# Kernel optimization log

Measured on AMD Instinct MI355X. Metric: run time of the kernel, lower is better.

## Reference

```python
"""Two-layer interleaved hybrid trunk for a chunk-causal streaming encoder.

Layer i uses token mixer (i mod 2):
  mixer 0: differential attention (Diff-Transformer) with rotary positions and a
           block-causal chunk mask (CHUNK = 64 frames),
  mixer 1: Conformer convolution module (pointwise+GLU -> causal depthwise conv
           width 31 -> LayerNorm over channels -> swish -> pointwise).
Every layer is followed by a dense SwiGLU FFN. Each sub-layer uses DeepNorm
post-normalisation: x <- LayerNorm(alpha * x + sublayer(x)).

Input  x: (BATCH, SEQ, D_MODEL) float32
Output  : (BATCH, SEQ, D_MODEL)
"""
import math
import jax, jax.numpy as jnp
from jax import lax

D_MODEL = 1024
BATCH = 4
SEQ = 8192
DEPTH = 2

CHUNK = 64
N_MIXERS = 2
N_ATTN_LAYERS = (DEPTH + 1) // 2
N_CONV_LAYERS = DEPTH // 2
N_HEADS = 8
HEAD_DIM = 64
V_DIM = 2 * HEAD_DIM
ROPE_THETA = 10000.0
Q_BLOCK = 128
CONV_WIDTH = 31
D_FF = -(-(8 * D_MODEL) // (3 * 256)) * 256
LN_EPS = 1e-5
DEEPNORM_ALPHA = (2.0 * DEPTH) ** 0.25
DEEPNORM_BETA = (8.0 * DEPTH) ** -0.25
MASK_VALUE = -1e30


def layer_norm(x, g, b):
    xf = x.astype(jnp.float32)
    mu = jnp.mean(xf, axis=-1, keepdims=True)
    var = jnp.mean(jnp.square(xf - mu), axis=-1, keepdims=True)
    y = (xf - mu) * lax.rsqrt(var + LN_EPS)
    return (y * g.astype(jnp.float32) + b.astype(jnp.float32)).astype(x.dtype)


def rms_norm(x, g):
    xf = x.astype(jnp.float32)
    y = xf * lax.rsqrt(jnp.mean(jnp.square(xf), axis=-1, keepdims=True) + LN_EPS)
    return (y * g.astype(jnp.float32)).astype(x.dtype)


def rope_tables(seq_len, dim):
    pos = jnp.arange(seq_len, dtype=jnp.float32)
    inv_freq = ROPE_THETA ** (-jnp.arange(0, dim, 2, dtype=jnp.float32) / dim)
    ang = pos[:, None] * inv_freq[None, :]
    return jnp.cos(ang), jnp.sin(ang)


def apply_rope(x, cos, sin):
    half = x.shape[-1] // 2
    x1, x2 = x[..., :half], x[..., half:]
    c = cos[None, :, None, None, :].astype(x.dtype)
    s = sin[None, :, None, None, :].astype(x.dtype)
    return jnp.concatenate([x1 * c - x2 * s, x2 * c + x1 * s], axis=-1)


def diff_attention(x, w_qkv, w_o, lq1, lk1, lq2, lk2, subln_g, lambda_init):
    B, S, D = x.shape
    n_blocks = S // Q_BLOCK
    qkv = x @ w_qkv
    q, k, v = jnp.split(qkv, 3, axis=-1)
    q = q.reshape(B, S, N_HEADS, 2, HEAD_DIM)
    k = k.reshape(B, S, N_HEADS, 2, HEAD_DIM)
    v = v.reshape(B, S, N_HEADS, V_DIM).transpose(0, 2, 1, 3)
    cos, sin = rope_tables(S, HEAD_DIM)
    q = apply_rope(q, cos, sin) * (HEAD_DIM ** -0.5)
    k = apply_rope(k, cos, sin)
    q = q.transpose(0, 2, 3, 1, 4)
    k = k.transpose(0, 2, 3, 1, 4)
    q_blocks = jnp.moveaxis(q.reshape(B, N_HEADS, 2, n_blocks, Q_BLOCK, HEAD_DIM), 3, 0)

    lam = (jnp.exp(jnp.sum(lq1.astype(jnp.float32) * lk1.astype(jnp.float32)))
           - jnp.exp(jnp.sum(lq2.astype(jnp.float32) * lk2.astype(jnp.float32)))
           + lambda_init)
    key_chunk = jnp.arange(S) // CHUNK

    def block_fn(args):
        qb, blk = args
        s = jnp.einsum('bhmqd,bhmkd->bhmqk', qb, k).astype(jnp.float32)
        q_chunk = (blk * Q_BLOCK + jnp.arange(Q_BLOCK)) // CHUNK
        mask = key_chunk[None, :] <= q_chunk[:, None]
        s = jnp.where(mask[None, None, None], s, MASK_VALUE)
        p = jax.nn.softmax(s, axis=-1)
        attn = p[:, :, 0] - lam * p[:, :, 1]
        return jnp.einsum('bhqk,bhkv->bhqv', attn.astype(v.dtype), v)

    out = lax.map(block_fn, (q_blocks, jnp.arange(n_blocks)))
    out = out.transpose(1, 0, 3, 2, 4).reshape(B, S, N_HEADS, V_DIM)
    out = rms_norm(out, subln_g) * (1.0 - lambda_init)
    return out.reshape(B, S, N_HEADS * V_DIM) @ w_o


def conformer_conv(x, w_pw1, b_pw1, w_dw, b_dw, ln_g, ln_b, w_pw2, b_pw2):
    D = x.shape[-1]
    h = x @ w_pw1 + b_pw1
    a, gate = jnp.split(h, 2, axis=-1)
    h = a * jax.nn.sigmoid(gate)
    h = jnp.pad(h, ((0, 0), (CONV_WIDTH - 1, 0), (0, 0)))
    h = lax.conv_general_dilated(
        h, w_dw[:, None, :].astype(h.dtype), window_strides=(1,), padding='VALID',
        dimension_numbers=('NWC', 'WIO', 'NWC'), feature_group_count=D) + b_dw
    h = layer_norm(h, ln_g, ln_b)
    h = jax.nn.silu(h)
    return h @ w_pw2 + b_pw2


def swiglu_ffn(x, w_gate, w_up, w_down):
    return (jax.nn.silu(x @ w_gate) * (x @ w_up)) @ w_down


def setup_inputs(seed: int = 0) -> dict:
    key = jax.random.key(seed)
    ks = jax.random.split(key, 24)
    D = D_MODEL
    nrm = lambda k, shape, scale: jax.random.normal(k, shape, jnp.float32) * scale
    return {
        "x": nrm(ks[0], (BATCH, SEQ, D), 1.0),
        "attn_w_qkv": nrm(ks[1], (N_ATTN_LAYERS, D, 3 * D), D ** -0.5),
        "attn_w_o": nrm(ks[2], (N_ATTN_LAYERS, N_HEADS * V_DIM, D), DEEPNORM_BETA * D ** -0.5),
        "attn_lambda_q1": nrm(ks[3], (N_ATTN_LAYERS, HEAD_DIM), 0.1),
        "attn_lambda_k1": nrm(ks[4], (N_ATTN_LAYERS, HEAD_DIM), 0.1),
        "attn_lambda_q2": nrm(ks[5], (N_ATTN_LAYERS, HEAD_DIM), 0.1),
        "attn_lambda_k2": nrm(ks[6], (N_ATTN_LAYERS, HEAD_DIM), 0.1),
        "attn_subln_g": 1.0 + nrm(ks[7], (N_ATTN_LAYERS, V_DIM), 0.02),
        "conv_w_pw1": nrm(ks[8], (N_CONV_LAYERS, D, 2 * D), D ** -0.5),
        "conv_b_pw1": nrm(ks[9], (N_CONV_LAYERS, 2 * D), 0.02),
        "conv_w_dw": nrm(ks[10], (N_CONV_LAYERS, CONV_WIDTH, D), CONV_WIDTH ** -0.5),
        "conv_b_dw": nrm(ks[11], (N_CONV_LAYERS, D), 0.02),
        "conv_ln_g": 1.0 + nrm(ks[12], (N_CONV_LAYERS, D), 0.02),
        "conv_ln_b": nrm(ks[13], (N_CONV_LAYERS, D), 0.02),
        "conv_w_pw2": nrm(ks[14], (N_CONV_LAYERS, D, D), DEEPNORM_BETA * D ** -0.5),
        "conv_b_pw2": nrm(ks[15], (N_CONV_LAYERS, D), 0.02),
        "ffn_w_gate": nrm(ks[16], (DEPTH, D, D_FF), D ** -0.5),
        "ffn_w_up": nrm(ks[17], (DEPTH, D, D_FF), D ** -0.5),
        "ffn_w_down": nrm(ks[18], (DEPTH, D_FF, D), DEEPNORM_BETA * D_FF ** -0.5),
        "ln_g": 1.0 + nrm(ks[19], (DEPTH, 2, D), 0.02),
        "ln_b": nrm(ks[20], (DEPTH, 2, D), 0.02),
    }


def reference(x, attn_w_qkv, attn_w_o, attn_lambda_q1, attn_lambda_k1, attn_lambda_q2,
              attn_lambda_k2, attn_subln_g, conv_w_pw1, conv_b_pw1, conv_w_dw, conv_b_dw,
              conv_ln_g, conv_ln_b, conv_w_pw2, conv_b_pw2, ffn_w_gate, ffn_w_up,
              ffn_w_down, ln_g, ln_b):
    for i in range(DEPTH):
        j = i // N_MIXERS
        if i % N_MIXERS == 0:
            lambda_init = 0.8 - 0.6 * math.exp(-0.3 * i)
            y = diff_attention(x, attn_w_qkv[j], attn_w_o[j], attn_lambda_q1[j],
                               attn_lambda_k1[j], attn_lambda_q2[j], attn_lambda_k2[j],
                               attn_subln_g[j], lambda_init)
        else:
            y = conformer_conv(x, conv_w_pw1[j], conv_b_pw1[j], conv_w_dw[j], conv_b_dw[j],
                               conv_ln_g[j], conv_ln_b[j], conv_w_pw2[j], conv_b_pw2[j])
        x = layer_norm(DEEPNORM_ALPHA * x + y, ln_g[i, 0], ln_b[i, 0])
        f = swiglu_ffn(x, ffn_w_gate[i], ffn_w_up[i], ffn_w_down[i])
        x = layer_norm(DEEPNORM_ALPHA * x + f, ln_g[i, 1], ln_b[i, 1])
    return x
```

## Files before the change

### kernel.hip

```cpp
#include <hip/hip_runtime.h>
#include <hip/hip_cooperative_groups.h>
#include <cstdio>
#include <cstdint>
namespace cg = cooperative_groups;
namespace pg8 {
#define PG8_LAS __attribute__((address_space(3)))
typedef unsigned short bf16_t;
typedef short bf16x8 __attribute__((ext_vector_type(8)));
typedef float f32x4 __attribute__((ext_vector_type(4)));
typedef unsigned u32x4 __attribute__((ext_vector_type(4)));
constexpr int BM = 256, BK = 64, HALF = 128, HTB = HALF * BK * 2  , STAGE_BYTES = 8 * HTB, NXCD = 8, WGM = 8;

__host__ __device__ __forceinline__ int lds_byte(int r, int c) { const int st = (r >> 4) * 2 + (c >> 5), rr = r & 15, cc = c & 31, ob = rr * 64 + cc * 2; return st * 1024 + (ob ^ (((ob >> 9) & 1) << 5)); }
__host__ __device__ __forceinline__ void stage_rc(int b, int& R, int& C) { const int st = b / 1024, sb = b % 1024, swz = sb ^ (((sb >> 9) & 1) << 5); R = (st >> 1) * 16 + swz / 64; C = (st & 1) * 32 + (swz % 64) / 2; }
__host__ __device__ __forceinline__ int perm32(int rho) { const int n = rho >> 4, i = rho & 15; return 8 * (i >> 2) + 4 * n + (i & 3); }

struct Unit { int pm, pn; };
struct Gemm { const bf16_t* A; const bf16_t* Bt; int M, N, K; };

struct StaticOrder {
    int nM, nN, nwg, G, c;
    __host__ __device__ void init(int M, int N, int G_, int c_) { nM = M / BM; nN = N / BM; nwg = nM * nN; G = G_; c = c_; }
    __host__ __device__ bool next(int i, Unit& u) const {
        const long L = (long)i * G + c; if (L >= nwg) return false;
// ... 114 lines not shown
};
template <int MODE> struct EpiResid {
    static constexpr bool PERM = false, AFTER_DRAIN = false;
    const float* xin; float* out; const float* st; const float* g; const float* b; const float* bias; float alpha;
    __device__ __forceinline__ void operator()(const f32x4 (&acc)[2][2][4][2], const Unit& u, int wr, int wc, int fr_in, int fq_in) const {
        int fr = fr_in, fq = fq_in; asm volatile("" : "+v"(fr), "+v"(fq));
        const int col0 = u.pn * BM + wc * 32 + 4 * fq;
#pragma unroll
        for (int bj = 0; bj < 2; ++bj)
#pragma unroll
            for (int n = 0; n < 2; ++n) { const int c = col0 + bj * HALF + n * 16;
                const f32x4 cv = bias ? *(const f32x4*)(bias + c) : (f32x4){0.f, 0.f, 0.f, 0.f};
                f32x4 gv = cv, bv = cv; if (MODE == 1) { gv = *(const f32x4*)(g + c); bv = *(const f32x4*)(b + c); }
#pragma unroll
                for (int ai = 0; ai < 2; ++ai)
#pragma unroll
                    for (int m = 0; m < 4; ++m) { const int row = u.pm * BM + ai * HALF + wr * 64 + m * 16 + fr; const size_t off = (size_t)row * 1024 + c;
                        f32x4 xv = *(const f32x4*)(xin + off);
                        if (MODE == 1) { const float mean = st[2 * row], rstd = st[2 * row + 1]; xv = (xv - mean) * rstd * gv + bv; }
                        *(f32x4*)(out + off) = xv * alpha + acc[ai][bj][m][n] + cv;
                        if (m & 1) asm volatile("" ::: "memory"); }
            }
    }
};

template <class Epi, class Sched, bool ALIGN_EPI = false, bool SP2 = false>
__device__ __forceinline__ void gemm_phase(PG8_LAS unsigned char* lds, const Gemm g, const Sched& S, const Epi& E) {
    int tid_l = threadIdx.x; asm volatile("" : "+v"(tid_l));
    const int tid = tid_l, wid = __builtin_amdgcn_readfirstlane(tid >> 6), lane = tid & 63, wr = wid >> 2, wc = wid & 3, fr = lane & 15, fq = lane >> 4;
    const int K = g.K, nt = K / BK;
    unsigned voffA[2], voffB[2];
#pragma unroll
    for (int i = 0; i < 2; ++i) { int R, C; stage_rc(tid * 16 + i * 8192, R, C); const int Rb = Epi::PERM ? ((R & ~31) + perm32(R & 31)) : R;
        voffA[i] = (unsigned)(R * K + C) * 2u; voffB[i] = (unsigned)(Rb * K + C) * 2u; }
    const size_t kstep = (size_t)(BK * 2);
    const size_t hstep = (size_t)HALF * K * 2;
    const size_t tstep = 2 * hstep;
    const unsigned ldsbase_ = (unsigned)(uintptr_t)lds;
    const unsigned ldsw = (unsigned)wid * 1024u;
    const int aoff = lds_byte(wr * 64 + fr, fq * 8), boff = lds_byte(wc * 32 + fr, fq * 8);
#define PG8_SA(b, h) (((b) * 2 + (h)) * HTB)
#define PG8_SB(b, h) ((4 + (b) * 2 + (h)) * HTB)
#define PG8_STAGE(bufoff, gbase, voff) do { _Pragma("unroll") for (int _i = 0; _i < 2; ++_i) \
        glds_s((const void*)(gbase), (voff)[_i], ldsbase_ + (unsigned)(bufoff) + ldsw + (unsigned)_i * 8192u); } while (0)
#define PG8_LDA(dst, b, h) do { _Pragma("unroll") for (int m = 0; m < 4; ++m) _Pragma("unroll") for (int k = 0; k < 2; ++k) dst[m][k] = *(const PG8_LAS bf16x8*)(lds + PG8_SA(b, h) + aoff + m * 2048 + k * 1024); } while (0)
#define PG8_LDB(dst, b, h) do { _Pragma("unroll") for (int n = 0; n < 2; ++n) _Pragma("unroll") for (int k = 0; k < 2; ++k) dst[n][k] = *(const PG8_LAS bf16x8*)(lds + PG8_SB(b, h) + boff + n * 2048 + k * 1024); } while (0)
#define PG8_MMA(ai, bj, At, Bt) do { __builtin_amdgcn_s_setprio(1); _Pragma("unroll") for (int m = 0; m < 4; ++m) _Pragma("unroll") for (int n = 0; n < 2; ++n) _Pragma("unroll") for (int k = 0; k < 2; ++k) \
        acc[ai][bj][m][n] = __builtin_amdgcn_mfma_f32_16x16x32_bf16(Bt[n][k], At[m][k], acc[ai][bj][m][n], 0, 0, 0); __builtin_amdgcn_s_setprio(0); } while (0)
#define PG8_WAIT_V(n) asm volatile("s_waitcnt vmcnt(" #n ")" ::: "memory")
#define PG8_WAIT_L(n) asm volatile("s_waitcnt lgkmcnt(" #n ")" ::: "memory")
#define PG8_BAR __builtin_amdgcn_s_barrier()
#define PG8_SCHED __builtin_amdgcn_sched_barrier(0)
    Unit cur, nxt; int ui = 0;
    if (!S.next(0, cur)) return;
    f32x4 acc[2][2][4][2];
#pragma unroll
    for (int a = 0; a < 2; ++a)
#pragma unroll
        for (int b = 0; b < 2; ++b)
#pragma unroll
            for (int m = 0; m < 4; ++m)
#pragma unroll
                for (int n = 0; n < 2; ++n) acc[a][b][m][n] = (f32x4){0.f, 0.f, 0.f, 0.f};
    bf16x8 At[4][2], B0[2][2], B1[2][2];
    const char* cA = (const char*)g.A + (size_t)cur.pm * tstep; const char* cB = (const char*)g.Bt + (size_t)cur.pn * tstep;
    S.a_ready(cur);
    if constexpr (SP2) {
        PG8_STAGE(PG8_SB(0, 0), cB, voffB); PG8_SCHED; PG8_STAGE(PG8_SB(0, 1), cB + hstep, voffB); PG8_SCHED; PG8_STAGE(PG8_SA(0, 0), cA, voffA); PG8_SCHED; PG8_STAGE(PG8_SA(0, 1), cA + hstep, voffA); PG8_SCHED;
        if (wr == 1) PG8_BAR;
        PG8_WAIT_V(2); PG8_BAR; PG8_SCHED;
        PG8_STAGE(PG8_SB(1, 0), cB + kstep, voffB); PG8_SCHED; PG8_STAGE(PG8_SA(1, 0), cA + kstep, voffA); PG8_SCHED; PG8_STAGE(PG8_SB(1, 1), cB + hstep + kstep, voffB); PG8_SCHED;
        PG8_WAIT_V(6); PG8_BAR; PG8_SCHED;
    } else {
        PG8_STAGE(PG8_SB(0, 0), cB, voffB); PG8_STAGE(PG8_SA(0, 0), cA, voffA); PG8_STAGE(PG8_SB(0, 1), cB + hstep, voffB); PG8_STAGE(PG8_SA(0, 1), cA + hstep, voffA);
        if (wr == 1) PG8_BAR;
        PG8_WAIT_V(4); PG8_BAR;
        PG8_STAGE(PG8_SB(1, 0), cB + kstep, voffB); PG8_STAGE(PG8_SA(1, 0), cA + kstep, voffA); PG8_STAGE(PG8_SB(1, 1), cB + hstep + kstep, voffB);
        PG8_WAIT_V(6); PG8_BAR;
    }
    for (;;) {
        const bool has_next = S.next(ui + 1, nxt);
        const char* nA = has_next ? (const char*)g.A + (size_t)nxt.pm * tstep : cA; const char* nB = has_next ? (const char*)g.Bt + (size_t)nxt.pn * tstep : cB;
        for (int t = 0; t < nt; t += 2) {
            const bool last = (t == nt - 2);
            const char* a1 = cA + (size_t)(t + 1) * kstep;
            const char* a2 = last ? nA : cA + (size_t)(t + 2) * kstep; const char* b2 = last ? nB : cB + (size_t)(t + 2) * kstep;
            const char* a3 = a2 + kstep; const char* b3 = b2 + kstep;
            if (last && has_next) S.a_ready(nxt);
            if constexpr (SP2) {
            PG8_LDB(B0, 0, 0); PG8_LDB(B1, 0, 1); PG8_SCHED; PG8_LDA(At, 0, 0); PG8_STAGE(PG8_SA(1, 1), a1 + hstep, voffA);
            PG8_WAIT_V(8); PG8_WAIT_L(0); PG8_BAR; PG8_MMA(0, 0, At, B0); PG8_MMA(0, 1, At, B1); PG8_BAR; PG8_SCHED;
            PG8_LDA(At, 0, 1); PG8_STAGE(PG8_SB(0, 0), b2, voffB); PG8_STAGE(PG8_SB(0, 1), b2 + hstep, voffB); PG8_STAGE(PG8_SA(0, 0), a2, voffA);
            PG8_WAIT_V(8); PG8_WAIT_L(0); PG8_BAR; PG8_MMA(1, 0, At, B0); PG8_MMA(1, 1, At, B1); PG8_BAR; PG8_SCHED;
            PG8_LDB(B0, 1, 0); PG8_LDB(B1, 1, 1); PG8_SCHED; PG8_LDA(At, 1, 0); PG8_STAGE(PG8_SA(0, 1), a2 + hstep, voffA);
            PG8_WAIT_V(8); PG8_WAIT_L(0); PG8_BAR; PG8_MMA(0, 0, At, B0); PG8_MMA(0, 1, At, B1); PG8_BAR; PG8_SCHED;
            PG8_LDA(At, 1, 1); PG8_STAGE(PG8_SB(1, 0), b3, voffB); PG8_STAGE(PG8_SB(1, 1), b3 + hstep, voffB); PG8_STAGE(PG8_SA(1, 0), a3, voffA);
            PG8_WAIT_V(8); PG8_WAIT_L(0); PG8_BAR; PG8_MMA(1, 0, At, B0); PG8_MMA(1, 1, At, B1); PG8_BAR; PG8_SCHED;
            } else {
            PG8_LDB(B0, 0, 0); PG8_SCHED; PG8_LDA(At, 0, 0); PG8_STAGE(PG8_SA(1, 1), a1 + hstep, voffA);
            PG8_WAIT_L(8); PG8_BAR; PG8_WAIT_L(0); PG8_MMA(0, 0, At, B0); PG8_BAR; PG8_SCHED;
            PG8_LDB(B1, 0, 1); PG8_STAGE(PG8_SB(0, 0), b2, voffB);
            PG8_BAR; PG8_WAIT_L(0); PG8_MMA(0, 1, At, B1); PG8_BAR;
            PG8_LDA(At, 0, 1); PG8_STAGE(PG8_SA(0, 0), a2, voffA);
            PG8_BAR; PG8_WAIT_L(0); PG8_MMA(1, 0, At, B0); PG8_BAR; PG8_SCHED;
            PG8_STAGE(PG8_SB(0, 1), b2 + hstep, voffB);
            PG8_WAIT_V(6); PG8_BAR; PG8_MMA(1, 1, At, B1); PG8_BAR;
            PG8_LDB(B0, 1, 0); PG8_SCHED; PG8_LDA(At, 1, 0); PG8_STAGE(PG8_SA(0, 1), a2 + hstep, voffA);
            PG8_WAIT_L(8); PG8_BAR; PG8_WAIT_L(0); PG8_MMA(0, 0, At, B0); PG8_BAR; PG8_SCHED;
            PG8_LDB(B1, 1, 1); PG8_STAGE(PG8_SB(1, 0), b3, voffB);
            PG8_BAR; PG8_WAIT_L(0); PG8_MMA(0, 1, At, B1); PG8_BAR;
            PG8_LDA(At, 1, 1); PG8_STAGE(PG8_SA(1, 0), a3, voffA);
            PG8_BAR; PG8_WAIT_L(0); PG8_MMA(1, 0, At, B0); PG8_BAR; PG8_SCHED;
            PG8_STAGE(PG8_SB(1, 1), b3 + hstep, voffB);
            PG8_WAIT_V(6); PG8_BAR; PG8_MMA(1, 1, At, B1); PG8_BAR;
            }
        }
        if constexpr (ALIGN_EPI) { if (wr == 0) PG8_BAR; }
        if constexpr (!Epi::AFTER_DRAIN) { E(acc, cur, wr, wc, fr, fq); S.done(cur); }
        if (!has_next) break;
#pragma unroll
        for (int a = 0; a < 2; ++a)
#pragma unroll
            for (int b = 0; b < 2; ++b)
#pragma unroll
                for (int m = 0; m < 4; ++m)
#pragma unroll
                    for (int n = 0; n < 2; ++n) acc[a][b][m][n] = (f32x4){0.f, 0.f, 0.f, 0.f};
        cur = nxt; cA = nA; cB = nB; ++ui;
        if constexpr (ALIGN_EPI) { if (wr == 1) PG8_BAR; }
    }
    PG8_WAIT_V(0);
    if constexpr (!ALIGN_EPI) { if (wr == 0) PG8_BAR; }
    PG8_BAR;
    if constexpr (Epi::AFTER_DRAIN) { E.fused(acc, cur, wr, wc, fr, fq, lds, wid, lane); S.done(cur); }
#undef PG8_SA
#undef PG8_SB
#undef PG8_STAGE
#undef PG8_LDA
#undef PG8_LDB
#undef PG8_MMA
#undef PG8_WAIT_V
#undef PG8_WAIT_L
#undef PG8_BAR
#undef PG8_SCHED
}
}

namespace att {
#define ALAS __attribute__((address_space(3)))
typedef unsigned short bf16_t;
typedef short bf16x8 __attribute__((ext_vector_type(8)));
typedef short s16x4 __attribute__((ext_vector_type(4)));
typedef short v4i16_t __attribute__((ext_vector_type(4)));
typedef float f32x16 __attribute__((ext_vector_type(16)));
typedef float f32x4 __attribute__((ext_vector_type(4)));
typedef unsigned u32x4 __attribute__((ext_vector_type(4)));
constexpr int SEQ = 8192, PITCH = 1024;
constexpr int KBYTES = 8192, VBYTES = 16384, BUFB = KBYTES + VBYTES, WSF_OFF = 2 * BUFB, STG_OFF = WSF_OFF + 8 * 64 * 4, LDS_BYTES = STG_OFF + 8 * 8192;
__device__ __forceinline__ int crow(int r, int hi) { return (r & 3) + 8 * (r >> 2) + 4 * hi; }
__device__ __forceinline__ unsigned f2bf(float f) { unsigned u = __builtin_bit_cast(unsigned, f); return (u + 0x7fffu + ((u >> 16) & 1u)) >> 16; }
__device__ __forceinline__ s16x4 vtr(const ALAS unsigned char* p) { return __builtin_bit_cast(s16x4, __builtin_amdgcn_ds_read_tr16_b64_v4i16((ALAS v4i16_t*)p)); }
__device__ __forceinline__ float swapsum(float v) { auto rr = __builtin_amdgcn_permlane32_swap(__float_as_uint(v), __float_as_uint(v), false, false); return __uint_as_float(rr[0]) + __uint_as_float(rr[1]); }
__device__ __forceinline__ float swapmax(float v) { auto rr = __builtin_amdgcn_permlane32_swap(__float_as_uint(v), __float_as_uint(v), false, false); return fmaxf(__uint_as_float(rr[0]), __uint_as_float(rr[1])); }
#define ATT_GLDS(g, l) __builtin_amdgcn_global_load_lds((const unsigned*)(g), (ALAS unsigned*)(l), 16, 0, 0)
#define ATT_LWAIT() asm volatile("s_waitcnt lgkmcnt(0)" ::: "memory")

__device__ __forceinline__ void attn_unit(int b, int h, int qb, const bf16_t* Q, const bf16_t* K, const bf16_t* V, bf16_t* O, float* scr, ALAS unsigned char* shm, float lam, float outscale, const float* subg) {
    int tid_l = threadIdx.x; asm volatile("" : "+v"(tid_l));
    const int tid = tid_l, lane = tid & 63, r32 = lane & 31, hi = lane >> 5; const int wid = __builtin_amdgcn_readfirstlane(tid >> 6);
    const size_t rowbase = (size_t)b * SEQ; const int q0 = qb * 256;
    const int NT = 4 * qb + 4, cw = 4 * qb + (wid >> 1);
    const unsigned shm0 = (unsigned)(uintptr_t)shm;
    ALAS float* wsf = (ALAS float*)(shm + WSF_OFF) + wid * 64;
    float* myscr = scr + ((((rowbase + q0) >> 5) + wid) * 8 + h) * 4096;
    f32x16 o[4];
    for (int m = 0; m < 2; ++m) {
        const bf16_t* Qw = Q + (rowbase + q0 + wid * 32) * PITCH + h * 128 + m * 64;
        const bf16_t* ksrc = K + rowbase * PITCH + h * 128 + m * 64 + wid * 8;
        const bf16_t* vsrc = V + (rowbase + 16 * (wid & 3)) * PITCH + h * 128 + (wid >> 2) * 32;
        const unsigned koff = (unsigned)lane * (PITCH * 2), voff = (unsigned)(lane >> 2) * (PITCH * 2) + (unsigned)(lane & 3) * 16u;
        bf16x8 qr[4];
#pragma unroll
        for (int d0 = 0; d0 < 4; ++d0) qr[d0] = *(const bf16x8*)(Qw + (size_t)r32 * PITCH + d0 * 16 + hi * 8);
        float mhat = -1e30f, l = 0.f;
#pragma unroll
        for (int d0 = 0; d0 < 4; ++d0)
#pragma unroll
            for (int r = 0; r < 16; ++r) o[d0][r] = 0.f;
#define ATT_DMA(t, bufoff) do { const size_t go_ = (size_t)(t) * 64 * PITCH; pg8::glds_s(ksrc + go_, koff, shm0 + (unsigned)(bufoff) + (unsigned)wid * 1024u); \
            pg8::glds_s(vsrc + go_, voff, shm0 + (unsigned)(bufoff) + KBYTES + (unsigned)wid * 1024u); pg8::glds_s(vsrc + go_ + 64, voff, shm0 + (unsigned)(bufoff) + KBYTES + (unsigned)(wid + 8) * 1024u); } while (0)
        ATT_DMA(0, 0);
        for (int j = 0; j < NT; ++j) {
            asm volatile("s_waitcnt vmcnt(0)" ::: "memory");
            __syncthreads();
            const int bo = (j & 1) * BUFB;
            if (j + 1 < NT) ATT_DMA(j + 1, BUFB - bo);
            if (j <= cw) {
                const ALAS unsigned char* kb = shm + bo + hi * 1024 + r32 * 16;
                f32x16 p0, p1;
#pragma unroll
                for (int r = 0; r < 16; ++r) { p0[r] = 0.f; p1[r] = 0.f; }
#pragma unroll
                for (int d0 = 0; d0 < 4; ++d0) {
                    const bf16x8 b0 = *(const ALAS bf16x8*)(kb + d0 * 2048), b1 = *(const ALAS bf16x8*)(kb + d0 * 2048 + 512);
                    p0 = __builtin_amdgcn_mfma_f32_32x32x16_bf16(b0, qr[d0], p0, 0, 0, 0);
                    p1 = __builtin_amdgcn_mfma_f32_32x32x16_bf16(b1, qr[d0], p1, 0, 0, 0);
                }
                float rm = fmaxf(p0[0], p1[0]);
#pragma unroll
                for (int r = 1; r < 16; ++r) rm = fmaxf(rm, fmaxf(p0[r], p1[r]));
                rm = swapmax(rm);
                if (__any(rm > mhat + 8.0f)) {
                    const float mnew = fmaxf(mhat, rm), f = __builtin_amdgcn_exp2f(mhat - mnew); mhat = mnew; l *= f;
                    ATT_LWAIT();
                    if (hi == 0) wsf[r32] = f;
                    ATT_LWAIT();
#pragma unroll
                    for (int r = 0; r < 16; ++r) { const float fr_ = wsf[crow(r, hi)];
#pragma unroll
                        for (int d0 = 0; d0 < 4; ++d0) o[d0][r] *= fr_; }
                    ATT_LWAIT();
                }
                float sacc = 0.f;
#pragma unroll
                for (int r = 0; r < 16; ++r) { p0[r] = __builtin_amdgcn_exp2f(p0[r] - mhat); p1[r] = __builtin_amdgcn_exp2f(p1[r] - mhat); sacc += p0[r] + p1[r]; }
                l += sacc;
                bf16x8 pw[4];
#pragma unroll
                for (int ks = 0; ks < 4; ++ks) { u32x4 w;
#pragma unroll
                    for (int i = 0; i < 4; ++i) { const int r = 8 * (ks & 1) + 2 * i; const float a = (ks < 2) ? p0[r] : p1[r], c = (ks < 2) ? p0[r + 1] : p1[r + 1]; w[i] = pg8::cvt_pk_bf16(a, c); }
                    pw[ks] = __builtin_bit_cast(bf16x8, w); }
                const ALAS unsigned char* vp = shm + bo + KBYTES + ((lane >> 4) & 1) * 32 + (lane & 3) * 8 + (4 * hi + ((lane & 15) >> 2)) * 64;
#pragma unroll
                for (int d0 = 0; d0 < 4; ++d0)
#pragma unroll
                    for (int ks = 0; ks < 4; ++ks) {
                        const s16x4 lo = vtr(vp + d0 * 4096 + ks * 1024), hh = vtr(vp + d0 * 4096 + ks * 1024 + 512);
                        const bf16x8 vf = (bf16x8){lo[0], lo[1], lo[2], lo[3], hh[0], hh[1], hh[2], hh[3]};
                        o[d0] = __builtin_amdgcn_mfma_f32_32x32x16_bf16(pw[ks], vf, o[d0], 0, 0, 0);
                    }
            }
        }
#undef ATT_DMA
        const float lt = swapsum(l);
        ATT_LWAIT();
        if (hi == 0) wsf[32 + r32] = 1.0f / lt;
        ATT_LWAIT();
        float rli[16];
#pragma unroll
        for (int r = 0; r < 16; ++r) rli[r] = wsf[32 + crow(r, hi)];
        ATT_LWAIT();
        float* sp = myscr + lane * 4; asm volatile("" : "+v"(sp));
        if (m == 0) {
#pragma unroll
            for (int d0 = 0; d0 < 4; ++d0) {
#pragma unroll
                for (int r4 = 0; r4 < 4; ++r4) { f32x4 v;
#pragma unroll
                    for (int i = 0; i < 4; ++i) v[i] = o[d0][4 * r4 + i] * rli[4 * r4 + i];
                    *(f32x4*)(sp + (d0 * 4 + r4) * 256) = v; }
                asm volatile("" ::: "memory"); }
        } else {
            float ss[16];
#pragma unroll
            for (int r = 0; r < 16; ++r) ss[r] = 0.f;
#pragma unroll
            for (int d0 = 0; d0 < 4; ++d0) {
#pragma unroll
                for (int r4 = 0; r4 < 4; ++r4) { const f32x4 v0 = *(const f32x4*)(sp + (d0 * 4 + r4) * 256);
#pragma unroll
                    for (int i = 0; i < 4; ++i) { const int r = 4 * r4 + i; const float v = v0[i] - lam * (o[d0][r] * rli[r]); o[d0][r] = v; ss[r] += v * v; } }
                asm volatile("" ::: "memory"); }
#pragma unroll
            for (int r = 0; r < 16; ++r) {
#pragma unroll
                for (int k = 1; k < 32; k <<= 1) ss[r] += __shfl_xor(ss[r], k);
                ss[r] = __builtin_amdgcn_rsqf(ss[r] * (1.0f / 128.0f) + 1e-5f) * outscale;
            }
            ALAS unsigned char* stw = shm + STG_OFF + wid * 8192;
            ALAS unsigned short* stg = (ALAS unsigned short*)stw + (4 * hi) * 128 + r32;
#pragma unroll
            for (int d0 = 0; d0 < 4; ++d0) { const float gg = subg[32 * d0 + r32];
#pragma unroll
                for (int r = 0; r < 16; ++r) stg[((r & 3) + 8 * (r >> 2)) * 128 + 32 * d0] = (unsigned short)f2bf(o[d0][r] * ss[r] * gg); }
            ATT_LWAIT();
            bf16_t* Ow = O + (rowbase + q0 + wid * 32 + (lane >> 4)) * PITCH + h * 128 + (lane & 15) * 8; asm volatile("" : "+v"(Ow));
#pragma unroll
            for (int i = 0; i < 8; ++i) { const u32x4 v = *(const ALAS u32x4*)(stw + i * 1024 + lane * 16); *(u32x4*)(Ow + (size_t)i * 4 * PITCH) = v; }
            ATT_LWAIT();
        }
    }
}
}

#ifndef PHMASK
#define PHMASK 0xFFFF
#endif
constexpr int NWAVES = 8;
constexpr int M = 32768, D = 1024, FF = 2816, SEQ = 8192;
constexpr float LN_EPS = 1e-5f;
constexpr float ALPHA = 1.4142135623730951f;
constexpr size_t MiB = 1u << 20;
constexpr size_t WS_ST = 1 * MiB;
constexpr size_t WS_TAB = 2 * MiB;
constexpr size_t WS_WQKV = 4 * MiB, WS_WO = 10 * MiB, WS_PW1 = 12 * MiB, WS_PW2 = 16 * MiB, WS_GU0 = 18 * MiB, WS_GU1 = 29 * MiB, WS_DN0 = 40 * MiB, WS_DN1 = 46 * MiB;
constexpr size_t WS_XN = 64 * MiB;
constexpr size_t WS_Q = 128 * MiB, WS_K = 192 * MiB, WS_V = 256 * MiB;
constexpr size_t WS_H = 128 * MiB;
constexpr size_t WS_G = 128 * MiB, WS_C = 192 * MiB;
constexpr size_t WS_Z = 320 * MiB;
constexpr size_t WS_END = 448 * MiB;
constexpr int LDS_BYTES = 147456;

#define LAS __attribute__((address_space(3)))
typedef unsigned short bf16;
typedef unsigned v4u __attribute__((ext_vector_type(4)));
typedef unsigned v2u __attribute__((ext_vector_type(2)));
typedef float f32x4 __attribute__((ext_vector_type(4)));
#define LDS_WAIT() asm volatile("s_waitcnt lgkmcnt(0)" ::: "memory")
__device__ __forceinline__ unsigned f2bf(float f) { unsigned u = __builtin_bit_cast(unsigned, f); return (u + 0x7fffu + ((u >> 16) & 1u)) >> 16; }
__device__ __forceinline__ unsigned pk2(float lo, float hi) { return f2bf(lo) | (f2bf(hi) << 16); }
__device__ __forceinline__ float wave_sum(float v) {
#pragma unroll
    for (int o = 1; o < 64; o <<= 1) v += __shfl_xor(v, o);
    return v;
}
__device__ __forceinline__ int map_row(int mode, int n) {
    if (mode == 1) {
        if (n >= 2048) return n;
        const int region = n >> 10, within = n & 1023, slice = within >> 6, d = within & 63;
        return 256 * (region * 4 + (slice >> 2)) + 128 * (d >> 5) + 32 * (slice & 3) + (d & 31);
    }
    if (mode == 2) { const int half = n >> 10, j = n & 1023; return 256 * (j >> 7) + 128 * half + (j & 127); }
    if (mode == 3) return 256 * (n >> 7) + (n & 127);
    if (mode == 4) return 256 * (n >> 7) + 128 + (n & 127);
    return n;
}
__device__ __forceinline__ void transpose_item(const float* W, int K, int N, bf16* WT, int mode, LAS float* scr, int item, int lane) {
    const int nblk = N / 32, kb = item / nblk, nb = item % nblk, k0 = 64 * kb, n0 = 32 * nb;
#pragma unroll 8
    for (int i = 0; i < 32; ++i) { const int kk = 2 * i + (lane >> 5); scr[kk * 33 + (lane & 31)] = W[(size_t)(k0 + kk) * N + n0 + (lane & 31)]; }
    LDS_WAIT(); asm volatile("" ::: "memory");
    const int c = lane & 7;
#pragma unroll
    for (int j = 0; j < 4; ++j) { const int n = (lane >> 3) + 8 * j; const LAS float* s = scr + (8 * c) * 33 + n;
        v4u o; o.x = pk2(s[0 * 33], s[1 * 33]); o.y = pk2(s[2 * 33], s[3 * 33]); o.z = pk2(s[4 * 33], s[5 * 33]); o.w = pk2(s[6 * 33], s[7 * 33]);
        *(v4u*)(WT + (size_t)map_row(mode, n0 + n) * K + k0 + 8 * c) = o; }
    LDS_WAIT(); asm volatile("" ::: "memory");
}

struct Args { const float* in[21]; float* out; unsigned char* ws; };

__device__ __forceinline__ void ln_phase(const float* Z, bf16* XN, float* ST, const float* g, const float* b, float* OUT, int gw, int NGW, int lane) {
    asm volatile("" : "+v"(lane));
    f32x4 gv[4], bv[4];
#pragma unroll
    for (int j = 0; j < 4; ++j) { gv[j] = *((const f32x4*)g + lane + 64 * j); bv[j] = *((const f32x4*)b + lane + 64 * j); }
    for (int row = gw; row < M; row += NGW) {
        const f32x4* zr = (const f32x4*)(Z + (size_t)row * D) + lane;
        f32x4 v[4]; float s = 0.f;
#pragma unroll
        for (int j = 0; j < 4; ++j) { v[j] = zr[64 * j]; s += (v[j].x + v[j].y) + (v[j].z + v[j].w); }
        const float mean = wave_sum(s) * (1.f / D); float s2 = 0.f;
#pragma unroll
        for (int j = 0; j < 4; ++j) { v[j] = v[j] - mean; s2 += (v[j].x * v[j].x + v[j].y * v[j].y) + (v[j].z * v[j].z + v[j].w * v[j].w); }
        const float rstd = 1.f / sqrtf(wave_sum(s2) * (1.f / D) + LN_EPS);
        if (OUT) {
            f32x4* orow = (f32x4*)(OUT + (size_t)row * D) + lane;
#pragma unroll
            for (int j = 0; j < 4; ++j) orow[64 * j] = v[j] * rstd * gv[j] + bv[j];
        } else {
            if (lane == 0) { ST[2 * row] = mean; ST[2 * row + 1] = rstd; }
            v2u* o8 = (v2u*)(XN + (size_t)row * D) + lane;
#pragma unroll
            for (int j = 0; j < 4; ++j) { const f32x4 y = v[j] * rstd * gv[j] + bv[j]; v2u w; w.x = pk2(y.x, y.y); w.y = pk2(y.z, y.w); o8[64 * j] = w; }
        }
    }
}

__global__ void __launch_bounds__(NWAVES * 64, 2) fwd_kernel(Args args) {
    extern __shared__ __attribute__((aligned(16))) unsigned char lds[];
    cg::grid_group grid = cg::this_grid();
    LAS unsigned char* L = (LAS unsigned char*)lds;
    const int tid = threadIdx.x, lane = tid & 63, wave = __builtin_amdgcn_readfirstlane(tid >> 6);
    const int G = gridDim.x, bx = blockIdx.x;
    const int vcu = (G % 8 == 0) ? (bx % 8) * (G / 8) + bx / 8 : bx;
    const int gw = vcu * NWAVES + wave, NGW = G * NWAVES;
    unsigned char* ws = args.ws;
    const float* x = args.in[0];
    const float *w_qkv = args.in[1], *w_o = args.in[2], *lq1 = args.in[3], *lk1 = args.in[4], *lq2 = args.in[5], *lk2 = args.in[6], *subln_g = args.in[7];
    const float *w_pw1 = args.in[8], *b_pw1 = args.in[9], *w_dw = args.in[10], *b_dw = args.in[11], *cln_g = args.in[12], *cln_b = args.in[13], *w_pw2 = args.in[14], *b_pw2 = args.in[15];
    const float *w_gate = args.in[16], *w_up = args.in[17], *w_down = args.in[18], *ln_g = args.in[19], *ln_b = args.in[20];
    float* ST = (float*)(ws + WS_ST); float* TAB = (float*)(ws + WS_TAB);
    bf16 *Wqkv_t = (bf16*)(ws + WS_WQKV), *Wo_t = (bf16*)(ws + WS_WO), *Wpw1_t = (bf16*)(ws + WS_PW1), *Wpw2_t = (bf16*)(ws + WS_PW2);
    bf16 *Wgu0 = (bf16*)(ws + WS_GU0), *Wgu1 = (bf16*)(ws + WS_GU1), *Wdn0 = (bf16*)(ws + WS_DN0), *Wdn1 = (bf16*)(ws + WS_DN1);
    bf16 *XN = (bf16*)(ws + WS_XN), *QB = (bf16*)(ws + WS_Q), *KB = (bf16*)(ws + WS_K), *VB = (bf16*)(ws + WS_V), *HB = (bf16*)(ws + WS_H), *GB = (bf16*)(ws + WS_G), *CB = (bf16*)(ws + WS_C);
    float* Z = (float*)(ws + WS_Z);

    {
        LAS float* scr = (LAS float*)(L + wave * 16384);
        constexpr int I_QKV = 16 * 96, I_O = 16 * 32, I_PW1 = 16 * 64, I_PW2 = 16 * 32, I_GU = 16 * 88, I_DN = 44 * 32;
        constexpr int NITEMS = I_QKV + I_O + I_PW1 + I_PW2 + 4 * I_GU + 2 * I_DN;
        for (int it = gw; it < NITEMS; it += NGW) {
            int r = it;
            if (r < I_QKV) { transpose_item(w_qkv, D, 3 * D, Wqkv_t, 1, scr, r, lane); continue; } r -= I_QKV;
            if (r < I_O) { transpose_item(w_o, D, D, Wo_t, 0, scr, r, lane); continue; } r -= I_O;
            if (r < I_PW1) { transpose_item(w_pw1, D, 2 * D, Wpw1_t, 2, scr, r, lane); continue; } r -= I_PW1;
            if (r < I_PW2) { transpose_item(w_pw2, D, D, Wpw2_t, 0, scr, r, lane); continue; } r -= I_PW2;
            if (r < I_GU) { transpose_item(w_gate, D, FF, Wgu0, 3, scr, r, lane); continue; } r -= I_GU;
            if (r < I_GU) { transpose_item(w_up, D, FF, Wgu0, 4, scr, r, lane); continue; } r -= I_GU;
            if (r < I_GU) { transpose_item(w_gate + (size_t)D * FF, D, FF, Wgu1, 3, scr, r, lane); continue; } r -= I_GU;
            if (r < I_GU) { transpose_item(w_up + (size_t)D * FF, D, FF, Wgu1, 4, scr, r, lane); continue; } r -= I_GU;
            if (r < I_DN) { transpose_item(w_down, FF, D, Wdn0, 0, scr, r, lane); continue; } r -= I_DN;
            transpose_item(w_down + (size_t)FF * D, FF, D, Wdn1, 0, scr, r, lane);
        }
        for (int row = gw; row < M; row += NGW) {
            const f32x4* xr = (const f32x4*)(x + (size_t)row * D) + lane; v2u* o8 = (v2u*)(XN + (size_t)row * D) + lane;
#pragma unroll
            for (int j = 0; j < 4; ++j) { const f32x4 y = xr[64 * j]; v2u w; w.x = pk2(y.x, y.y); w.y = pk2(y.z, y.w); o8[64 * j] = w; }
        }
        for (int e = bx * (NWAVES * 64) + tid; e < SEQ * 32; e += G * NWAVES * 64) {
            const int pos = e >> 5, i = e & 31, i8 = i & 7, i3 = i >> 3;
            double c = (i8 == 0) ? 1.0 : (i8 == 1) ? 0.7498942093324559 : (i8 == 2) ? 0.5623413251903491 : (i8 == 3) ? 0.4216965034285822 : (i8 == 4) ? 0.31622776601683794 : (i8 == 5) ? 0.23713737056616552 : (i8 == 6) ? 0.1778279410038923 : 0.1333521432163324;
            c *= (i3 == 0) ? 1.0 : (i3 == 1) ? 0.1 : (i3 == 2) ? 0.01 : 0.001;
            const double rev = (double)pos * c * 0.15915494309189535;
            const float fr = (float)(rev - __builtin_floor(rev));
            TAB[pos * 64 + i] = __builtin_amdgcn_cosf(fr); TAB[pos * 64 + 32 + i] = __builtin_amdgcn_sinf(fr);
        }
    }
    grid.sync();

    if (PHMASK & (1 << 1)) {
        pg8::Gemm g{XN, Wqkv_t, M, 3 * D, D}; pg8::StaticOrder S; S.init(M, 3 * D, G, bx);
        pg8::EpiQKV E{QB, KB, VB, TAB, 0.125f * 1.4426950408889634f};
        pg8::gemm_phase<pg8::EpiQKV, pg8::StaticOrder, true, true>(L, g, S, E);
    }
    grid.sync();

    if (PHMASK & (1 << 2)) {
        const float d1 = wave_sum(lq1[lane] * lk1[lane]), d2 = wave_sum(lq2[lane] * lk2[lane]);
        const float lam = __expf(d1) - __expf(d2) + 0.2f;
        for (int idx = vcu; idx < 1024; idx += G) {
            const int v = idx & 255, i = idx >> 8, bh = v >> 3, s = v & 7;
            const int qb = (i == 0) ? 31 - s : (i == 1) ? 16 + s : (i == 2) ? 15 - s : s;
            att::attn_unit(bh >> 3, bh & 7, qb, QB, KB, VB, XN, Z, L, lam, 0.8f, subln_g);
        }
    }
    grid.sync();

    if (PHMASK & (1 << 3)) {
        pg8::Gemm g{XN, Wo_t, M, D, D}; pg8::StaticOrder S; S.init(M, D, G, bx);
        pg8::EpiResid<0> E{x, Z, nullptr, nullptr, nullptr, nullptr, ALPHA};
        pg8::gemm_phase<pg8::EpiResid<0>, pg8::StaticOrder, true, true>(L, g, S, E);
    }
    grid.sync();
    ln_phase(Z, XN, ST, ln_g, ln_b, nullptr, gw, NGW, lane);
    grid.sync();

    for (int layer = 0; layer < 2; ++layer) {
        if (layer == 1) {
            if (PHMASK & (1 << 8)) {
                pg8::Gemm g{XN, Wpw1_t, M, 2 * D, D}; pg8::StaticOrder S; S.init(M, 2 * D, G, bx);
                pg8::EpiGLU E{GB, b_pw1};
                pg8::gemm_phase<pg8::EpiGLU, pg8::StaticOrder, true, true>(L, g, S, E);
            }
            grid.sync();
            if (PHMASK & (1 << 9)) {
                int ctid = threadIdx.x; asm volatile("" : "+v"(ctid));
                const int clane = ctid & 63, cwave = __builtin_amdgcn_readfirstlane(ctid >> 6);
                LAS unsigned* tile = (LAS unsigned*)L;
                LAS float* red = (LAS float*)(L + 126976);
                LAS float* stat = red + 512;
                float w0[31], w1[31];
#pragma unroll
                for (int t = 0; t < 31; ++t) { w0[t] = w_dw[t * D + 2 * ctid]; w1[t] = w_dw[t * D + 2 * ctid + 1]; }
                const float bd0 = b_dw[2 * ctid], bd1 = b_dw[2 * ctid + 1], g0 = cln_g[2 * ctid], g1 = cln_g[2 * ctid + 1], bb0 = cln_b[2 * ctid], bb1 = cln_b[2 * ctid + 1];
                for (int unit = vcu; unit < M / 32; unit += G) {
                    const int row0 = unit * 32, s0 = row0 & (SEQ - 1);
                    __syncthreads();
                    for (int p = ctid; p < 62 * 128; p += NWAVES * 64) { const int rr = p >> 7, ch = p & 127;
                        v4u v = (v4u){0u, 0u, 0u, 0u}; if (s0 - 30 + rr >= 0) v = *(const v4u*)(GB + (size_t)(row0 - 30 + rr) * D + ch * 8);
                        *(LAS v4u*)(L + rr * 2048 + ch * 16) = v; }
                    __syncthreads();
#pragma unroll 1
                    for (int r = 0; r < 32; ++r) {
                        float y0 = bd0, y1 = bd1; const LAS unsigned* tp = tile + r * 512 + ctid;
#pragma unroll
                        for (int t = 0; t < 31; ++t) { const unsigned u = tp[t * 512]; y0 += w0[t] * __uint_as_float(u << 16); y1 += w1[t] * __uint_as_float(u & 0xffff0000u); }
                        const float s = wave_sum(y0 + y1), q = wave_sum(y0 * y0 + y1 * y1);
                        if (clane == 0) { red[(cwave * 32 + r) * 2] = s; red[(cwave * 32 + r) * 2 + 1] = q; }
                    }
                    __syncthreads();
                    if (ctid < 32) { float s = 0.f, q = 0.f;
#pragma unroll
                        for (int w = 0; w < 8; ++w) { s += red[(w * 32 + ctid) * 2]; q += red[(w * 32 + ctid) * 2 + 1]; }
                        const float mean = s * (1.f / D), var = q * (1.f / D) - mean * mean;
                        stat[2 * ctid] = mean; stat[2 * ctid + 1] = 1.f / sqrtf(fmaxf(var, 0.f) + LN_EPS); }
                    __syncthreads();
#pragma unroll 1
                    for (int r = 0; r < 32; ++r) {
                        float y0 = bd0, y1 = bd1; const LAS unsigned* tp = tile + r * 512 + ctid;
#pragma unroll
                        for (int t = 0; t < 31; ++t) { const unsigned u = tp[t * 512]; y0 += w0[t] * __uint_as_float(u << 16); y1 += w1[t] * __uint_as_float(u & 0xffff0000u); }
                        const float mean = stat[2 * r], rstd = stat[2 * r + 1];
                        float n0 = (y0 - mean) * rstd * g0 + bb0, n1 = (y1 - mean) * rstd * g1 + bb1;
                        n0 = n0 * __builtin_amdgcn_rcpf(1.0f + __builtin_amdgcn_exp2f(n0 * -1.4426950408889634f));
                        n1 = n1 * __builtin_amdgcn_rcpf(1.0f + __builtin_amdgcn_exp2f(n1 * -1.4426950408889634f));
                        *(unsigned*)(CB + (size_t)(row0 + r) * D + 2 * ctid) = pk2(n0, n1);
                    }
                }
                __syncthreads();
            }
            grid.sync();
            if (PHMASK & (1 << 10)) {
                pg8::Gemm g{CB, Wpw2_t, M, D, D}; pg8::StaticOrder S; S.init(M, D, G, bx);
                pg8::EpiResid<1> E{Z, Z, ST, ln_g + 1 * D, ln_b + 1 * D, b_pw2, ALPHA};
                pg8::gemm_phase<pg8::EpiResid<1>, pg8::StaticOrder, true, true>(L, g, S, E);
            }
            grid.sync();
            ln_phase(Z, XN, ST, ln_g + 2 * D, ln_b + 2 * D, nullptr, gw, NGW, lane);
            grid.sync();
        }
        if (PHMASK & (1 << 5)) {
            pg8::Gemm g{XN, layer ? Wgu1 : Wgu0, M, 2 * FF, D}; pg8::StaticOrder S; S.init(M, 2 * FF, G, bx);
            pg8::EpiSwiGLU E{HB, FF};
            pg8::gemm_phase<pg8::EpiSwiGLU, pg8::StaticOrder, true, true>(L, g, S, E);
        }
        grid.sync();
        if (PHMASK & (1 << 6)) {
            pg8::Gemm g{HB, layer ? Wdn1 : Wdn0, M, D, FF}; pg8::StaticOrder S; S.init(M, D, G, bx);
            pg8::EpiResid<1> E{Z, Z, ST, ln_g + (2 * layer) * D, ln_b + (2 * layer) * D, nullptr, ALPHA};
            pg8::gemm_phase<pg8::EpiResid<1>, pg8::StaticOrder, true, true>(L, g, S, E);
        }
        grid.sync();
        if (layer == 0) { ln_phase(Z, XN, ST, ln_g + 1 * D, ln_b + 1 * D, nullptr, gw, NGW, lane); grid.sync(); }
        else ln_phase(Z, nullptr, ST, ln_g + 3 * D, ln_b + 3 * D, args.out, gw, NGW, lane);
    }
}

extern "C" void kernel_launch(void* const* d_in, const int* in_sizes, int n_in, void* d_out, int out_size, void* d_ws, size_t ws_size, hipStream_t stream) {
    static int grid = 0;
    if (grid == 0) {
        if (n_in != 21 || out_size != M * D || ws_size < WS_END) { fprintf(stderr, "kernel_launch: unexpected shapes (n_in %d out %d ws %zu)\n", n_in, out_size, ws_size); grid = -1; return; }
        int dev = 0, cus = 0, per_cu = 0;
        hipGetDevice(&dev); hipDeviceGetAttribute(&cus, hipDeviceAttributeMultiprocessorCount, dev);
        if (hipFuncSetAttribute((const void*)fwd_kernel, hipFuncAttributeMaxDynamicSharedMemorySize, LDS_BYTES) != hipSuccess) { fprintf(stderr, "kernel_launch: hipFuncSetAttribute failed\n"); grid = -1; return; }
        hipOccupancyMaxActiveBlocksPerMultiprocessor(&per_cu, (const void*)fwd_kernel, NWAVES * 64, LDS_BYTES);
        (void)hipGetLastError();
        grid = cus * (per_cu > 0 ? 1 : 1);
        if (grid > 256) grid = 256;
        grid &= ~7;
        fprintf(stderr, "kernel_launch: cus %d per_cu %d grid %d\n", cus, per_cu, grid);
    }
    if (grid <= 0) return;
    Args a{};
    for (int i = 0; i < 21; ++i) a.in[i] = (const float*)d_in[i];
    a.out = (float*)d_out; a.ws = (unsigned char*)d_ws;
    void* kargs[] = {&a};
    hipError_t e = hipLaunchCooperativeKernel((const void*)fwd_kernel, dim3(grid), dim3(NWAVES * 64), kargs, LDS_BYTES, stream);
    if (e != hipSuccess) fprintf(stderr, "kernel_launch: cooperative launch failed: %s (grid %d)\n", hipGetErrorString(e), grid);
}
```

Measured before the change: 3.586 ms.

## Replace cooperative grid.sync with hierarchical per-XCD atomic barrier

Adds a two-level grid barrier: blocks first arrive on a per-XCD counter, and the last arrival on each XCD then joins a top-level counter across XCDs. Every grid.sync after the first is replaced with it. The aim is to cut cross-die atomic traffic and wait time at the roughly dozen phase boundaries. It adds spin-with-timeout logic and relies on a hardware register read for the XCC id, and the relaxed atomics plus fences bring some risk to memory ordering.

```diff
diff --git a/kernel.hip b/kernel.hip
--- a/kernel.hip
+++ b/kernel.hip
@@ -440,6 +440,7 @@
 constexpr float LN_EPS = 1e-5f;
 constexpr float ALPHA = 1.4142135623730951f;
 constexpr size_t MiB = 1u << 20;
+constexpr size_t WS_BAR = 0;
 constexpr size_t WS_ST = 1 * MiB;
 constexpr size_t WS_TAB = 2 * MiB;
 constexpr size_t WS_WQKV = 4 * MiB, WS_WO = 10 * MiB, WS_PW1 = 12 * MiB, WS_PW2 = 16 * MiB, WS_GU0 = 18 * MiB, WS_GU1 = 29 * MiB, WS_DN0 = 40 * MiB, WS_DN1 = 46 * MiB;
@@ -486,6 +487,74 @@
         v4u o; o.x = pk2(s[0 * 33], s[1 * 33]); o.y = pk2(s[2 * 33], s[3 * 33]); o.z = pk2(s[4 * 33], s[5 * 33]); o.w = pk2(s[6 * 33], s[7 * 33]);
         *(v4u*)(WT + (size_t)map_row(mode, n0 + n) * K + k0 + 8 * c) = o; }
     LDS_WAIT(); asm volatile("" ::: "memory");
+}
+
+#define XB_TMO      128
+#define XB_XCNT(j)  (256  + 64 * (j))
+#define XB_XSUB(j)  (1280 + 64 * (j))
+#define XB_XGEN(j)  (2304 + 64 * (j))
+#define XB_TOP      3328
+#define XB_TOPGEN   3392
+#define XCD_BAR_WORDS 3456
+#define XB_SPIN_CAP (1u << 18)
+
+__device__ __forceinline__ unsigned xb_ld(unsigned* p)              { return __hip_atomic_load(p, __ATOMIC_RELAXED, __HIP_MEMORY_SCOPE_AGENT); }
+__device__ __forceinline__ unsigned xb_add(unsigned* p, unsigned v) { return __hip_atomic_fetch_add(p, v, __ATOMIC_RELAXED, __HIP_MEMORY_SCOPE_AGENT); }
+__device__ __forceinline__ unsigned xb_xcc_id() { return (unsigned)__builtin_amdgcn_s_getreg((3 << 11) | 20) & 0xFu; }
+#define XB_SPIN(cond, bar) do { unsigned _sp = 0; while (cond) { __builtin_amdgcn_s_sleep(1); \
+    if ((++_sp & 255u) == 0u) { if (xb_ld(&(bar)[XB_TMO])) break; if (_sp > XB_SPIN_CAP) { atomicAdd(&(bar)[XB_TMO], 1u); break; } } } } while (0)
+
+struct XcdBarrier {
+    unsigned* bar; unsigned x;
+    volatile LAS unsigned* st;
+};
+
+__device__ __forceinline__ XcdBarrier xcd_barrier_post(unsigned* bar, volatile LAS unsigned* st) {
+    XcdBarrier b; b.bar = bar; b.x = xb_xcc_id(); b.st = st;
+    if (threadIdx.x == 0) (void)xb_add(&bar[XB_XCNT(b.x)], 1u);
+    return b;
+}
+__device__ __forceinline__ void xcd_barrier_complete(unsigned* bar, unsigned x, unsigned& nloc, unsigned& nx) {
+    const unsigned G = gridDim.x * gridDim.y * gridDim.z;
+    unsigned sum, cnt, mine, sp = 0u;
+    for (;;) {
+        sum = 0u; cnt = 0u; mine = 0u;
+#pragma unroll
+        for (unsigned j = 0; j < 16; ++j) { const unsigned c = xb_ld(&bar[XB_XCNT(j)]); sum += c; cnt += (c > 0u) ? 1u : 0u; mine = (j == x) ? c : mine; }
+        if (sum == G) break;
+        __builtin_amdgcn_s_sleep(1);
+        if ((++sp & 255u) == 0u) { if (xb_ld(&bar[XB_TMO])) break; if (sp > XB_SPIN_CAP) { atomicAdd(&bar[XB_TMO], 1u); break; } }
+    }
+    nloc = mine > 0u ? mine : 1u; nx = cnt > 0u ? cnt : 1u;
+}
+
+__device__ __forceinline__ void xcd_barrier(const XcdBarrier& b) {
+    asm volatile("s_waitcnt vmcnt(0)" ::: "memory");
+    __syncthreads();
+    if (threadIdx.x == 0) {
+        unsigned* bar = b.bar;
+        __builtin_amdgcn_s_waitcnt(0);
+        unsigned nloc = b.st[0], nx = b.st[1];
+        if (nloc == 0u) { xcd_barrier_complete(bar, b.x, nloc, nx); b.st[0] = nloc; b.st[1] = nx; }
+        const unsigned old = xb_add(&bar[XB_XSUB(b.x)], 1u);
+        const unsigned gen = old / nloc;
+        if (old + 1u == (gen + 1u) * nloc) {
+            __builtin_amdgcn_fence(__ATOMIC_RELEASE, "agent");
+            asm volatile("s_waitcnt vmcnt(0)" ::: "memory");
+            const unsigned og = xb_add(&bar[XB_TOP], 1u);
+            const unsigned tg = og / nx;
+            if (og + 1u == (tg + 1u) * nx) xb_add(&bar[XB_TOPGEN], 1u);
+            else XB_SPIN(xb_ld(&bar[XB_TOPGEN]) == tg, bar);
+            __builtin_amdgcn_fence(__ATOMIC_ACQUIRE, "agent");
+            xb_add(&bar[XB_XGEN(b.x)], 1u);
+            asm volatile("s_waitcnt vmcnt(0)" ::: "memory");
+        } else {
+            XB_SPIN(xb_ld(&bar[XB_XGEN(b.x)]) == gen, bar);
+            __builtin_amdgcn_fence(__ATOMIC_ACQUIRE, "agent");
+            asm volatile("s_waitcnt vmcnt(0)" ::: "memory");
+        }
+    }
+    __syncthreads();
 }
 
 struct Args { const float* in[21]; float* out; unsigned char* ws; };
@@ -536,6 +605,10 @@
     bf16 *XN = (bf16*)(ws + WS_XN), *QB = (bf16*)(ws + WS_Q), *KB = (bf16*)(ws + WS_K), *VB = (bf16*)(ws + WS_V), *HB = (bf16*)(ws + WS_H), *GB = (bf16*)(ws + WS_G), *CB = (bf16*)(ws + WS_C);
     float* Z = (float*)(ws + WS_Z);
 
+    volatile LAS unsigned* xbst = (volatile LAS unsigned*)(L + LDS_BYTES - 64);
+    if (tid < 2) xbst[tid] = 0u;
+    if (bx == 0) for (int u = tid; u < XCD_BAR_WORDS; u += NWAVES * 64) __hip_atomic_store((unsigned*)(ws + WS_BAR) + u, 0u, __ATOMIC_RELAXED, __HIP_MEMORY_SCOPE_AGENT);
+    __syncthreads();
     {
         LAS float* scr = (LAS float*)(L + wave * 16384);
         constexpr int I_QKV = 16 * 96, I_O = 16 * 32, I_PW1 = 16 * 64, I_PW2 = 16 * 32, I_GU = 16 * 88, I_DN = 44 * 32;
@@ -568,13 +641,14 @@
         }
     }
     grid.sync();
+    const XcdBarrier xbar = xcd_barrier_post((unsigned*)(ws + WS_BAR), xbst);
 
     if (PHMASK & (1 << 1)) {
         pg8::Gemm g{XN, Wqkv_t, M, 3 * D, D}; pg8::StaticOrder S; S.init(M, 3 * D, G, bx);
         pg8::EpiQKV E{QB, KB, VB, TAB, 0.125f * 1.4426950408889634f};
         pg8::gemm_phase<pg8::EpiQKV, pg8::StaticOrder, true, true>(L, g, S, E);
     }
-    grid.sync();
+    xcd_barrier(xbar);
 
     if (PHMASK & (1 << 2)) {
         const float d1 = wave_sum(lq1[lane] * lk1[lane]), d2 = wave_sum(lq2[lane] * lk2[lane]);
@@ -585,16 +659,16 @@
             att::attn_unit(bh >> 3, bh & 7, qb, QB, KB, VB, XN, Z, L, lam, 0.8f, subln_g);
         }
     }
-    grid.sync();
+    xcd_barrier(xbar);
 
     if (PHMASK & (1 << 3)) {
         pg8::Gemm g{XN, Wo_t, M, D, D}; pg8::StaticOrder S; S.init(M, D, G, bx);
         pg8::EpiResid<0> E{x, Z, nullptr, nullptr, nullptr, nullptr, ALPHA};
         pg8::gemm_phase<pg8::EpiResid<0>, pg8::StaticOrder, true, true>(L, g, S, E);
     }
-    grid.sync();
+    xcd_barrier(xbar);
     ln_phase(Z, XN, ST, ln_g, ln_b, nullptr, gw, NGW, lane);
-    grid.sync();
+    xcd_barrier(xbar);
 
     for (int layer = 0; layer < 2; ++layer) {
         if (layer == 1) {
@@ -603,7 +677,7 @@
                 pg8::EpiGLU E{GB, b_pw1};
                 pg8::gemm_phase<pg8::EpiGLU, pg8::StaticOrder, true, true>(L, g, S, E);
             }
-            grid.sync();
+            xcd_barrier(xbar);
             if (PHMASK & (1 << 9)) {
                 int ctid = threadIdx.x; asm volatile("" : "+v"(ctid));
                 const int clane = ctid & 63, cwave = __builtin_amdgcn_readfirstlane(ctid >> 6);
@@ -650,29 +724,29 @@
                 }
                 __syncthreads();
             }
-            grid.sync();
+            xcd_barrier(xbar);
             if (PHMASK & (1 << 10)) {
                 pg8::Gemm g{CB, Wpw2_t, M, D, D}; pg8::StaticOrder S; S.init(M, D, G, bx);
                 pg8::EpiResid<1> E{Z, Z, ST, ln_g + 1 * D, ln_b + 1 * D, b_pw2, ALPHA};
                 pg8::gemm_phase<pg8::EpiResid<1>, pg8::StaticOrder, true, true>(L, g, S, E);
             }
-            grid.sync();
+            xcd_barrier(xbar);
             ln_phase(Z, XN, ST, ln_g + 2 * D, ln_b + 2 * D, nullptr, gw, NGW, lane);
-            grid.sync();
+            xcd_barrier(xbar);
         }
         if (PHMASK & (1 << 5)) {
             pg8::Gemm g{XN, layer ? Wgu1 : Wgu0, M, 2 * FF, D}; pg8::StaticOrder S; S.init(M, 2 * FF, G, bx);
             pg8::EpiSwiGLU E{HB, FF};
             pg8::gemm_phase<pg8::EpiSwiGLU, pg8::StaticOrder, true, true>(L, g, S, E);
         }
-        grid.sync();
+        xcd_barrier(xbar);
         if (PHMASK & (1 << 6)) {
             pg8::Gemm g{HB, layer ? Wdn1 : Wdn0, M, D, FF}; pg8::StaticOrder S; S.init(M, D, G, bx);
             pg8::EpiResid<1> E{Z, Z, ST, ln_g + (2 * layer) * D, ln_b + (2 * layer) * D, nullptr, ALPHA};
             pg8::gemm_phase<pg8::EpiResid<1>, pg8::StaticOrder, true, true>(L, g, S, E);
         }
-        grid.sync();
-        if (layer == 0) { ln_phase(Z, XN, ST, ln_g + 1 * D, ln_b + 1 * D, nullptr, gw, NGW, lane); grid.sync(); }
+        xcd_barrier(xbar);
+        if (layer == 0) { ln_phase(Z, XN, ST, ln_g + 1 * D, ln_b + 1 * D, nullptr, gw, NGW, lane); xcd_barrier(xbar); }
         else ln_phase(Z, nullptr, ST, ln_g + 3 * D, ln_b + 3 * D, args.out, gw, NGW, lane);
     }
 }
```

Measured after the change: 3.321 ms. 7.4% less time.
